# Performance work log

Measured on AMD Instinct MI355X. Metric: run time of the kernel, lower is better.

The kernel has to match this reference:

```python
import math
import jax, jax.numpy as jnp
from jax import lax
import numpy as np

D_MODEL = 1024
BATCH = 32
SEQ = 256
DEPTH = 4
DEC_BATCH = 4
DEC_SEQ = 2048
PAST_LEN = 512

GRID_W = 64
NA_HEADS = 8
NA_DH = 64
NA_ROWS = 8
NA_COLS = 16
NA_QCOL_BLOCK = 16
NA_KCOL_BLOCK = 32
DIFF_HEADS = 4
DIFF_DH = 64
RET_HEADS = 8
RET_DH = 64
RET_CHUNK = 128
LRU_WIDTH = 512
LRU_BLOCKS = 8
LRU_CONV = 4
LRU_C = 8.0
N_BRANCH = 4
BRANCH_W = 512
D_FF = 4 * D_MODEL
ROPE_BASE = 10000.0
QUERY_BLOCK = 128
EPS = 1e-6
NEG_INF = -1e30

NA_W = NA_HEADS * NA_DH
DIFF_QK_W = 2 * DIFF_HEADS * DIFF_DH
DIFF_V_W = DIFF_HEADS * 2 * DIFF_DH
RET_W = RET_HEADS * RET_DH
IN_WIDTHS = (NA_W, NA_W, NA_W, DIFF_QK_W, DIFF_QK_W, DIFF_V_W, RET_W, RET_W, RET_W, RET_W, LRU_WIDTH, LRU_WIDTH, N_BRANCH * D_MODEL)
IN_WIDTH = sum(IN_WIDTHS)


def rmsnorm(x, g):
    xf = x.astype(jnp.float32)
    y = xf * lax.rsqrt(jnp.mean(jnp.square(xf), axis=-1, keepdims=True) + EPS)
    return (y * g.astype(jnp.float32)).astype(x.dtype)


def modulation(cond, ada_w, ada_b):
    m = jax.nn.silu(cond) @ ada_w + ada_b
    return [part[:, None, :] for part in jnp.split(m, 6, axis=-1)]


def split_cols(z):
    outs = []
    start = 0
    for w in IN_WIDTHS:
        outs.append(z[..., start:start + w])
        start += w
    return outs


def split_heads(z, n_heads):
    b, t, _ = z.shape
    return z.reshape(b, t, n_heads, -1).transpose(0, 2, 1, 3)


def merge_heads(z):
    b, h, t, d = z.shape
    return z.transpose(0, 2, 1, 3).reshape(b, t, h * d)


def diff_qk_heads(z):
    b, t, _ = z.shape
    return z.reshape(b, t, 2, DIFF_HEADS, DIFF_DH).transpose(0, 2, 3, 1, 4)


def axial_angles(n, dim):
    t = jnp.arange(n)
    quarter = dim // 4
    inv = ROPE_BASE ** (-jnp.arange(quarter, dtype=jnp.float32) / quarter)
    ang_r = (t // GRID_W).astype(jnp.float32)[:, None] * inv
    ang_c = (t % GRID_W).astype(jnp.float32)[:, None] * inv
    return ang_r, ang_c


def rotate(x, ang):
    x1, x2 = jnp.split(x, 2, axis=-1)
    cos = jnp.cos(ang).astype(x.dtype)
    sin = jnp.sin(ang).astype(x.dtype)
    return jnp.concatenate([x1 * cos - x2 * sin, x2 * cos + x1 * sin], axis=-1)


def axial_rope(x, ang_r, ang_c):
    xr, xc = jnp.split(x, 2, axis=-1)
    return jnp.concatenate([rotate(xr, ang_r), rotate(xc, ang_c)], axis=-1)


def dense_attention(q, k, v):
    b, h, nq, d = q.shape
    nb = nq // QUERY_BLOCK
    scale = d ** -0.5
    qb = q.reshape(b, h, nb, QUERY_BLOCK, d).transpose(2, 0, 1, 3, 4)

    def one_block(qi):
        s = jnp.einsum('bhqd,bhkd->bhqk', qi, k).astype(jnp.float32) * scale
        p = jax.nn.softmax(s, axis=-1).astype(v.dtype)
        return jnp.einsum('bhqk,bhkd->bhqd', p, v)

    o = lax.map(one_block, qb)
    return o.transpose(1, 2, 0, 3, 4).reshape(b, h, nq, d)


def diff_attention(q, k, v, lam):
    b, _, h, nq, d = q.shape
    nb = nq // QUERY_BLOCK
    scale = d ** -0.5
    qb = q.reshape(b, 2, h, nb, QUERY_BLOCK, d).transpose(3, 0, 1, 2, 4, 5)

    def one_block(qi):
        s = jnp.einsum('bchqd,bchkd->bchqk', qi, k).astype(jnp.float32) * scale
        p = jax.nn.softmax(s, axis=-1)
        a = (p[:, 0] - lam * p[:, 1]).astype(v.dtype)
        return jnp.einsum('bhqk,bhkd->bhqd', a, v)

    o = lax.map(one_block, qb)
    return o.transpose(1, 2, 0, 3, 4).reshape(b, h, nq, v.shape[-1])


def neighbourhood_attention(q, k, v, k_ctx, v_ctx, rpb):
    b, h, n, d = q.shape
    rows = n // GRID_W
    kr = min(NA_ROWS, rows)
    ncb = GRID_W // NA_QCOL_BLOCK
    nloc = kr * NA_KCOL_BLOCK
    scale = d ** -0.5
    qcol = np.arange(GRID_W).reshape(ncb, NA_QCOL_BLOCK)
    kc0 = np.clip(np.arange(ncb) * NA_QCOL_BLOCK - NA_COLS // 2, 0, GRID_W - NA_KCOL_BLOCK)
    kcol = kc0[:, None] + np.arange(NA_KCOL_BLOCK)[None, :]
    cstart = np.clip(qcol - NA_COLS // 2, 0, GRID_W - NA_COLS)
    col_ok = jnp.asarray((kcol[:, None, :] >= cstart[:, :, None]) & (kcol[:, None, :] < cstart[:, :, None] + NA_COLS))
    dc_idx = np.clip(kcol[:, None, :] - qcol[:, :, None] + NA_COLS - 1, 0, 2 * NA_COLS - 2)
    bias_cols = rpb[:, :, dc_idx]
    kg = k.reshape(b, h, rows, GRID_W, d)
    vg = v.reshape(b, h, rows, GRID_W, d)
    qg = q.reshape(b, h, rows, ncb, NA_QCOL_BLOCK, d).transpose(2, 0, 1, 3, 4, 5)

    def one_row(args):
        r, qr = args
        rs = jnp.clip(r - kr // 2, 0, rows - kr)
        k_win = lax.dynamic_slice_in_dim(kg, rs, kr, axis=2)[:, :, :, kcol].transpose(0, 1, 3, 2, 4, 5)
        v_win = lax.dynamic_slice_in_dim(vg, rs, kr, axis=2)[:, :, :, kcol].transpose(0, 1, 3, 2, 4, 5)
        dr = rs + jnp.arange(kr) - r + NA_ROWS - 1
        bias = bias_cols[:, dr].transpose(0, 2, 3, 1, 4).astype(jnp.float32)
        s_loc = jnp.einsum('bhjqd,bhjikd->bhjqik', qr, k_win).astype(jnp.float32) * scale + bias
        s_loc = jnp.where(col_ok[:, :, None, :], s_loc, NEG_INF)
        s_ctx = jnp.einsum('bhjqd,bhpd->bhjqp', qr, k_ctx).astype(jnp.float32) * scale
        s = jnp.concatenate([s_loc.reshape(b, h, ncb, NA_QCOL_BLOCK, nloc), s_ctx], axis=-1)
        p = jax.nn.softmax(s, axis=-1).astype(v.dtype)
        o_loc = jnp.einsum('bhjqn,bhjnd->bhjqd', p[..., :nloc], v_win.reshape(b, h, ncb, nloc, d))
        o_ctx = jnp.einsum('bhjqp,bhpd->bhjqd', p[..., nloc:], v_ctx)
        return o_loc + o_ctx

    o = lax.map(one_row, (jnp.arange(rows), qg))
    return o.transpose(1, 2, 0, 3, 4, 5).reshape(b, h, n, d)


def retention_chunkwise(q, k, v, log_g, s0, include_diag):
    b, h, t, _ = q.shape
    dv = v.shape[-1]
    nc = t // RET_CHUNK
    f32 = jnp.float32
    pos = jnp.arange(RET_CHUNK, dtype=f32)
    rel = pos[:, None] - pos[None, :]
    mask = rel >= 0 if include_diag else rel > 0
    lg = log_g.astype(f32)
    dmat = jnp.where(mask, jnp.exp(jnp.where(mask, rel, 0.0) * lg[:, None, None]), 0.0)
    xi = jnp.exp((pos + 1.0) * lg[:, None])[..., None]
    zeta = jnp.exp((RET_CHUNK - 1.0 - pos) * lg[:, None])[..., None]
    g_chunk = jnp.exp(RET_CHUNK * lg)[:, None, None]

    def chunks(z):
        return z.astype(f32).reshape(b, h, nc, RET_CHUNK, -1).transpose(2, 0, 1, 3, 4)

    def step(s, qkv):
        qc, kc, vc = qkv
        inner = jnp.einsum('bhnd,bhmd->bhnm', qc, kc) * dmat
        o = jnp.einsum('bhnm,bhme->bhne', inner, vc) + jnp.einsum('bhnd,bhde->bhne', qc, s) * xi
        s = g_chunk * s + jnp.einsum('bhmd,bhme->bhde', kc * zeta, vc)
        return s, o

    s_fin, o = lax.scan(step, s0.astype(f32), (chunks(q), chunks(k), chunks(v)))
    return o.transpose(1, 2, 0, 3, 4).reshape(b, h, t, dv), s_fin


def retention_bidir(q, k, v, lg_f, lg_b, s_f0, s_b0):
    o_f, s_f = retention_chunkwise(q, k, v, lg_f, s_f0, True)
    o_b, s_b = retention_chunkwise(q[:, :, ::-1], k[:, :, ::-1], v[:, :, ::-1], lg_b, s_b0, False)
    return o_f + o_b[:, :, ::-1], s_f, s_b


def centred_dwconv(x, w, bias):
    ch = x.shape[-1]
    y = lax.conv_general_dilated(x, w[:, None, :].astype(x.dtype), window_strides=(1,),
                                 padding=[((LRU_CONV - 1) // 2, LRU_CONV // 2)],
                                 dimension_numbers=('NWC', 'WIO', 'NWC'), feature_group_count=ch)
    return y + bias


def rglru_gates(x, wa, ba, wx, bx, lam):
    b, t, w = x.shape
    xf = x.astype(jnp.float32)
    xb = xf.reshape(b, t, LRU_BLOCKS, -1)
    r = jax.nn.sigmoid(jnp.einsum('btnd,nde->btne', xb, wa.astype(jnp.float32)).reshape(b, t, w) + ba.astype(jnp.float32))
    i = jax.nn.sigmoid(jnp.einsum('btnd,nde->btne', xb, wx.astype(jnp.float32)).reshape(b, t, w) + bx.astype(jnp.float32))
    log_a = -LRU_C * r * jax.nn.softplus(-lam.astype(jnp.float32))
    a = jnp.exp(log_a)
    u = jnp.sqrt(-jnp.expm1(2.0 * log_a)) * (i * xf)
    return a, u


def linear_scan(a, u, h0):
    u = u.at[:, 0].add(a[:, 0] * h0.astype(jnp.float32))

    def combine(left, right):
        a_l, u_l = left
        a_r, u_r = right
        return a_l * a_r, a_r * u_l + u_r

    _, hs = lax.associative_scan(combine, (a, u), axis=1)
    return hs


def rglru_bidir(x, p_fwd, p_bwd, h_f0, h_b0):
    a, u = rglru_gates(x, *p_fwd)
    h_f = linear_scan(a, u, h_f0)
    a, u = rglru_gates(x[:, ::-1], *p_bwd)
    h_b = linear_scan(a, u, h_b0)
    return h_f + h_b[:, ::-1], h_f[:, -1], h_b[:, -1]


def merge_branches(ys, gate_logits, w_branch, w_out):
    y = jnp.stack(ys, axis=-2)
    proj = jnp.einsum('btkw,kwd->btkd', y, w_branch)
    g = jax.nn.sigmoid(gate_logits.reshape(gate_logits.shape[:-1] + (N_BRANCH, D_MODEL)))
    return jnp.sum(g * proj, axis=-2) @ w_out


# ... rest of the reference not shown
```

## Files before the change

kernel.hip:

```cpp
#include <hip/hip_runtime.h>
#include <hip/hip_cooperative_groups.h>
#include <cstdio>
namespace cg = cooperative_groups;

#ifndef ONE_LAUNCH
#define ONE_LAUNCH 1
#endif

typedef unsigned short bf16_t;
using bf16x8 = __attribute__((ext_vector_type(8))) short;
using bf16x4 = __attribute__((ext_vector_type(4))) short;
using f32x4 = __attribute__((ext_vector_type(4))) float;
using u32x4 = __attribute__((ext_vector_type(4))) unsigned;
#define DI __device__ __forceinline__
#define MFMA16(a, b, c) __builtin_amdgcn_mfma_f32_16x16x32_bf16((a), (b), (c), 0, 0, 0)

struct P {
  const float* in[44];
  float* out;
  char* ws;
};

constexpr int D = 1024, NCTX = 8192;
constexpr int ZLD = 4160;
// ... 598 lines not shown
                     (bf16_t*)(ws + WS_WIN) + (size_t)tc * 64 * 1024 + tr * 64, 1024, tile);
      continue;
    }
    q -= 2560;
    if (q < 512) {
      int tr = q / 16, tc = q % 16;
      transpose_tile(p.in[40] + (size_t)l * 2048 * 1024 + (size_t)tr * 64 * 1024 + tc * 64, 1024,
                     (bf16_t*)(ws + WS_WBR) + (size_t)tc * 64 * 2048 + tr * 64, 2048, tile);
      continue;
    }
    q -= 512;
    if (q < 256) {
      int tr = q / 16, tc = q % 16;
      transpose_tile(p.in[41] + (size_t)l * 1024 * 1024 + (size_t)tr * 64 * 1024 + tc * 64, 1024,
                     (bf16_t*)(ws + WS_WOUT) + (size_t)tc * 64 * 1024 + tr * 64, 1024, tile);
      continue;
    }
    q -= 256;
    if (q < 1024) {
      int tr = q / 64, tc = q % 64;
      transpose_tile(p.in[42] + (size_t)l * 1024 * 4096 + (size_t)tr * 64 * 4096 + tc * 64, 4096,
                     (bf16_t*)(ws + WS_W1) + (size_t)tc * 64 * 1024 + tr * 64, 1024, tile);
      continue;
    }
    q -= 1024;
    if (q < 1024) {
      int tr = q / 16, tc = q % 16;
      transpose_tile(p.in[43] + (size_t)l * 4096 * 1024 + (size_t)tr * 64 * 1024 + tc * 64, 1024,
                     (bf16_t*)(ws + WS_W2) + (size_t)tc * 64 * 4096 + tr * 64, 4096, tile);
      continue;
    }
    q -= 1024;
    if (q < 32) {
      int type = q >> 3, n = q & 7;
      const float* src = (type == 0 ? p.in[30] : type == 1 ? p.in[32] : type == 2 ? p.in[35] : p.in[37]) + (size_t)(l * 8 + n) * 4096;
      transpose_tile(src, 64, (bf16_t*)(ws + WS_WLRU) + (size_t)(type * 8 + n) * 4096, 64, tile);
      continue;
    }
    q -= 32;
    if (q < 256) {
      int bh = q >> 3, tr = q & 7, b = bh >> 3, h = bh & 7;
      transpose_tile(p.in[3] + ((size_t)((b * 4 + l) * 8 + h)) * 32768 + (size_t)tr * 64 * 64, 64,
                     (bf16_t*)(ws + WS_CVNA) + (size_t)bh * 32768 + tr * 64, 512, tile);
      continue;
    }
    q -= 256;
    if (q < 256) {
      int bh = q >> 4, t2 = q & 15, tr = t2 >> 1, tc = t2 & 1, b = bh >> 2, h = bh & 3;
      transpose_tile(p.in[5] + ((size_t)((b * 4 + l) * 4 + h)) * 65536 + (size_t)tr * 64 * 128 + tc * 64, 128,
                     (bf16_t*)(ws + WS_CVDF) + (size_t)bh * 65536 + (size_t)tc * 64 * 512 + tr * 64, 512, tile);
      continue;
    }
    q -= 256;
    {
      int tensor = q >> 8, b = (q >> 6) & 3, chunk = q & 63;
      const float* src = (tensor == 0 ? p.in[2] : p.in[4]) + (size_t)(b * 4 + l) * 262144 + (size_t)chunk * 4096;
      bf16_t* dst = (bf16_t*)(ws + (tensor == 0 ? WS_CKNA : WS_CKDF)) + (size_t)b * 262144 + (size_t)chunk * 4096;
#pragma unroll
      for (int i = 0; i < 4; ++i) {
        int e = (otid() + i * 256) * 4;
        float4 v = *(const float4*)(src + e);
        *(bf16x4*)(dst + e) = pack4(v.x, v.y, v.z, v.w);
      }
    }
  }
}

DI void phase_row(const P& p, int l, int mode) {
  const int tid_ = otid(), lane = tid_ & 63, wid = tid_ >> 6;
  const float* MOD = (const float*)(p.ws + WS_MOD);
  float* X = p.out;
  bf16_t* H = (bf16_t*)(p.ws + WS_H);
  const bf16_t* Y = (const bf16_t*)(p.ws + WS_Y);
  const bool from_inputs = (mode == 0 || (mode == 1 && l == 0));
  auto xsrc = [&](int r) -> const float* {
    return from_inputs ? ((r < NCTX) ? (p.in[0] + (size_t)r * D) : (p.in[1] + (size_t)(r - NCTX) * D)) : (X + (size_t)r * D);
  };
  int rb = blockIdx.x;
  if (rb >= 4096) return;
  float4 xn[4];
  bf16x4 yn[4];
  {
    const int r = rb * 4 + wid;
    const float* xs = xsrc(r);
#pragma unroll
    for (int j = 0; j < 4; ++j) xn[j] = *(const float4*)(xs + j * 256 + lane * 4);
    if (mode != 0) {
#pragma unroll
      for (int j = 0; j < 4; ++j) yn[j] = *(const bf16x4*)(Y + (size_t)r * D + j * 256 + lane * 4);
    }
  }
  for (; rb < 4096; rb += gridDim.x) {
    const int r = rb * 4 + wid;
    const int mi = r < NCTX ? 0 : 1 + ((r - NCTX) >> 11);
    float4 xv[4], yv[4];
#pragma unroll
    for (int j = 0; j < 4; ++j) { xv[j] = xn[j]; yv[j] = make_float4(bfs2f(yn[j][0]), bfs2f(yn[j][1]), bfs2f(yn[j][2]), bfs2f(yn[j][3])); }
    {
      const int rbn = (rb + (int)gridDim.x < 4096) ? rb + (int)gridDim.x : rb;
      const int rn = rbn * 4 + wid;
      const float* xs = xsrc(rn);
#pragma unroll
      for (int j = 0; j < 4; ++j) xn[j] = *(const float4*)(xs + j * 256 + lane * 4);
      if (mode != 0) {
#pragma unroll
        for (int j = 0; j < 4; ++j) yn[j] = *(const bf16x4*)(Y + (size_t)rn * D + j * 256 + lane * 4);
      }
    }
    if (mode != 0) {
      float ss = 0.f;
#pragma unroll
      for (int j = 0; j < 4; ++j) ss += yv[j].x * yv[j].x + yv[j].y * yv[j].y + yv[j].z * yv[j].z + yv[j].w * yv[j].w;
      ss = wave_sum(ss);
      const float rs = rsqrtf(ss * (1.f / 1024.f) + 1e-6f);
      const float* gpost = (mode == 1 ? p.in[15] : p.in[17]) + l * D;
      const float* gate = MOD + (size_t)(l * 5 + mi) * 6144 + (mode == 1 ? 2048 : 5120);
#pragma unroll
      for (int j = 0; j < 4; ++j) {
        float4 g = *(const float4*)(gpost + j * 256 + lane * 4);
        float4 gt = *(const float4*)(gate + j * 256 + lane * 4);
        xv[j].x += gt.x * (yv[j].x * rs * g.x);
        xv[j].y += gt.y * (yv[j].y * rs * g.y);
        xv[j].z += gt.z * (yv[j].z * rs * g.z);
        xv[j].w += gt.w * (yv[j].w * rs * g.w);
        *(float4*)(X + (size_t)r * D + j * 256 + lane * 4) = xv[j];
      }
    }
    int ln, off_sh, off_sc;
    const float* gpre;
    if (mode == 0) { ln = 0; gpre = p.in[14]; off_sh = 0; off_sc = 1024; }
    else if (mode == 1) { ln = l; gpre = p.in[16] + l * D; off_sh = 3072; off_sc = 4096; }
    else { ln = l + 1; gpre = p.in[14] + (l + 1) * D; off_sh = 0; off_sc = 1024; }
    if (ln < 4) {
      float ss = 0.f;
#pragma unroll
      for (int j = 0; j < 4; ++j) ss += xv[j].x * xv[j].x + xv[j].y * xv[j].y + xv[j].z * xv[j].z + xv[j].w * xv[j].w;
      ss = wave_sum(ss);
      const float rs = rsqrtf(ss * (1.f / 1024.f) + 1e-6f);
      const float* mrow = MOD + (size_t)(ln * 5 + mi) * 6144;
#pragma unroll
      for (int j = 0; j < 4; ++j) {
        int c = j * 256 + lane * 4;
        float4 g = *(const float4*)(gpre + c);
        float4 sc = *(const float4*)(mrow + off_sc + c);
        float4 sh = *(const float4*)(mrow + off_sh + c);
        *(bf16x4*)(H + (size_t)r * D + c) = pack4(xv[j].x * rs * g.x * (1.f + sc.x) + sh.x, xv[j].y * rs * g.y * (1.f + sc.y) + sh.y,
                                                  xv[j].z * rs * g.z * (1.f + sc.z) + sh.z, xv[j].w * rs * g.w * (1.f + sc.w) + sh.w);
      }
    }
  }
}

constexpr int ATT_BUF = 192 * LDT;
DI void qk_scores(const bf16x8 (&qf)[2], const bf16_t* sK, f32x4 (&S)[4], int fr, int fq) {
  __builtin_amdgcn_s_setprio(1);
#pragma unroll
  for (int s = 0; s < 4; ++s) {
    f32x4 z = {0.f, 0.f, 0.f, 0.f};
#pragma unroll
    for (int ks = 0; ks < 2; ++ks) {
      bf16x8 a = *(const bf16x8*)(sK + (16 * s + fr) * LDT + ks * 32 + fq * 8);
      z = MFMA16(a, qf[ks], z);
    }
    S[s] = z;
  }
  __builtin_amdgcn_s_setprio(0);
}
template <int DV>
DI void pv_step(const bf16x8 (&pb)[2], const bf16_t* sV, f32x4 (&O)[DV / 16], int fr, int fq) {
  __builtin_amdgcn_s_setprio(1);
#pragma unroll
  for (int dt = 0; dt < DV / 16; ++dt) {
#pragma unroll
    for (int s2 = 0; s2 < 2; ++s2) {
      const bf16_t* base = sV + (dt * 16 + fr) * LDT + 32 * s2 + 4 * fq;
      bf16x4 lo = *(const bf16x4*)base;
      bf16x4 hi = *(const bf16x4*)(base + 16);
      bf16x8 a = __builtin_shufflevector(lo, hi, 0, 1, 2, 3, 4, 5, 6, 7);
      O[dt] = MFMA16(a, pb[s2], O[dt]);
    }
  }
  __builtin_amdgcn_s_setprio(0);
}
template <int DV>
DI void softmax_pv(f32x4 (&S)[4], const bf16_t* sV, f32x4 (&O)[DV / 16], float& m, float& lsum, int fr, int fq) {
  float tm = -1e30f;
#pragma unroll
  for (int s = 0; s < 4; ++s)
#pragma unroll
    for (int i = 0; i < 4; ++i) tm = fmaxf(tm, S[s][i]);
  tm = xmax32(xmax16(tm));
  const float mn = fmaxf(m, tm);
  const float alpha = __builtin_amdgcn_exp2f(m - mn);
  const bool grew = mn != m;
  m = mn;
  float ps = 0.f;
#pragma unroll
  for (int s = 0; s < 4; ++s)
#pragma unroll
    for (int i = 0; i < 4; ++i) {
      float pv = __builtin_amdgcn_exp2f(S[s][i] - mn);
      S[s][i] = pv;
      ps += pv;
    }
  lsum = lsum * alpha + ps;
  if (__any(grew)) {
#pragma unroll
    for (int dt = 0; dt < DV / 16; ++dt) {
      O[dt][0] *= alpha; O[dt][1] *= alpha; O[dt][2] *= alpha; O[dt][3] *= alpha;
    }
  }
  bf16x8 pb[2];
  pb[0] = pack8(S[0], S[1]);
  pb[1] = pack8(S[2], S[3]);
  pv_step<DV>(pb, sV, O, fr, fq);
}
template <int DV, bool SOFTMAX, int TPS, class TileFn, class ScoreFn>
DI void attn_loop(int ntiles, TileFn&& tile, ScoreFn&& score, const bf16x8 (&qf)[2], f32x4 (&O)[DV / 16], float& m, float& lsum,
                  bf16_t* smem, int tid) {
  const int lane = tid & 63, fr = lane & 15, fq = lane >> 4;
  constexpr int TILE_EL = (64 + DV) * LDT, STAGE_EL = TPS * TILE_EL;
  u32x4 rkA[TPS][2], rvA[TPS][DV / 32], rkB[TPS][2], rvB[TPS][DV / 32];
  const int sr = tid >> 3, sc = (tid & 7) * 8;
  auto gload = [&](int step, u32x4 (&rk)[TPS][2], u32x4 (&rv)[TPS][DV / 32]) __attribute__((always_inline)) {
#pragma unroll
    for (int u = 0; u < TPS; ++u) {
      const bf16_t* Kg; const bf16_t* Vg; int ldk, ldv;
      tile(step * TPS + u, Kg, ldk, Vg, ldv);
#pragma unroll
      for (int i = 0; i < 2; ++i) rk[u][i] = *(const u32x4*)(Kg + (size_t)(sr + i * 32) * ldk + sc);
#pragma unroll
      for (int i = 0; i < DV / 32; ++i) rv[u][i] = *(const u32x4*)(Vg + (size_t)(sr + i * 32) * ldv + sc);
    }
  };
  auto sstore = [&](int buf, const u32x4 (&rk)[TPS][2], const u32x4 (&rv)[TPS][DV / 32]) __attribute__((always_inline)) {
#pragma unroll
    for (int u = 0; u < TPS; ++u) {
      bf16_t* sK = smem + buf * STAGE_EL + u * TILE_EL;
      bf16_t* sV = sK + 64 * LDT;
#pragma unroll
      for (int i = 0; i < 2; ++i) *(u32x4*)(sK + (sr + i * 32) * LDT + sc) = rk[u][i];
#pragma unroll
      for (int i = 0; i < DV / 32; ++i) *(u32x4*)(sV + (sr + i * 32) * LDT + sc) = rv[u][i];
    }
  };
  auto compute = [&](int buf, int step) __attribute__((always_inline)) {
#pragma unroll
    for (int u = 0; u < TPS; ++u) {
      const bf16_t* sK = smem + buf * STAGE_EL + u * TILE_EL;
      const bf16_t* sV = sK + 64 * LDT;
      f32x4 S[4];
      qk_scores(qf, sK, S, fr, fq);
      score(step * TPS + u, S);
      if (SOFTMAX) {
        softmax_pv<DV>(S, sV, O, m, lsum, fr, fq);
      } else {
        bf16x8 pb[2];
        pb[0] = pack8(S[0], S[1]);
        pb[1] = pack8(S[2], S[3]);
        pv_step<DV>(pb, sV, O, fr, fq);
      }
    }
  };
  const int nsteps = ntiles / TPS, last = nsteps - 1;
  if (TPS > 1) {
    gload(0, rkA, rvA);
    sstore(0, rkA, rvA);
    __syncthreads();
    for (int j = 0; j < nsteps; ++j) {
      gload(j + 1 < last ? j + 1 : last, rkA, rvA);
      asm volatile("" ::: "memory");
      compute(j & 1, j);
      __builtin_amdgcn_sched_barrier(0);
      sstore((j + 1) & 1, rkA, rvA);
      __syncthreads();
    }
    return;
  }
  gload(0, rkA, rvA);
  gload(last < 1 ? last : 1, rkB, rvB);
  sstore(0, rkA, rvA);
  __syncthreads();
  for (int j = 0; j < nsteps; j += 2) {
    gload(j + 2 < last ? j + 2 : last, rkA, rvA);
    asm volatile("" ::: "memory");
    compute(0, j);
    __builtin_amdgcn_sched_barrier(0);
    sstore(1, rkB, rvB);
    __syncthreads();
    if (j + 1 >= nsteps) break;
    gload(j + 3 < last ? j + 3 : last, rkB, rvB);
    asm volatile("" ::: "memory");
    compute(1, j + 1);
    __builtin_amdgcn_sched_barrier(0);
    sstore(0, rkA, rvA);
    __syncthreads();
  }
}
DI void scale_scores(f32x4 (&S)[4]) {
#pragma unroll
  for (int s = 0; s < 4; ++s) { S[s][0] *= 0.18033688f; S[s][1] *= 0.18033688f; S[s][2] *= 0.18033688f; S[s][3] *= 0.18033688f; }
}

DI void dense_item(const P& p, int b, int h, int qb, char* smem) {
  const int tid = otid(), lane = tid & 63, wid = tid >> 6, fr = lane & 15, fq = lane >> 4;
  const bf16_t* Z = (const bf16_t*)(p.ws + WS_Z);
  const bf16_t* VT = (const bf16_t*)(p.ws + WS_VTNA) + (size_t)(b * 512 + h * 64) * 256;
  bf16_t* Y4 = (bf16_t*)(p.ws + WS_Y4);
  const int rowbase = b * 256;
  const int qrow = rowbase + qb * 64 + wid * 16 + fr;
  bf16x8 qf[2];
#pragma unroll
  for (int ks = 0; ks < 2; ++ks) qf[ks] = *(const bf16x8*)(Z + (size_t)qrow * ZLD + ZC_NAQ + h * 64 + ks * 32 + fq * 8);
  f32x4 O[4];
#pragma unroll
  for (int dt = 0; dt < 4; ++dt) O[dt] = f32x4{0.f, 0.f, 0.f, 0.f};
  float m = -1e30f, lsum = 0.f;
  const bf16_t* Kb = Z + (size_t)rowbase * ZLD + ZC_NAK + h * 64;
  attn_loop<64, true, 2>(4,
      [&](int j, const bf16_t*& Kg, int& ldk, const bf16_t*& Vg, int& ldv) __attribute__((always_inline)) { Kg = Kb + (size_t)j * 64 * ZLD; ldk = ZLD; Vg = VT + j * 64; ldv = 256; },
      [&](int, f32x4 (&S)[4]) __attribute__((always_inline)) { scale_scores(S); }, qf, O, m, lsum, (bf16_t*)smem, tid);
  const float lt = xsum32(xsum16(lsum));
  const float inv = 1.f / lt;
#pragma unroll
  for (int dt = 0; dt < 4; ++dt)
    *(bf16x4*)(Y4 + (size_t)qrow * 2048 + h * 64 + dt * 16 + fq * 4) = pack4(O[dt][0] * inv, O[dt][1] * inv, O[dt][2] * inv, O[dt][3] * inv);
}

DI void na_item(const P& p, int l, int b, int h, int r, char* smem) {
  float* srpb = (float*)(smem + 73728);
  const int tid = otid(), lane = tid & 63, wid = tid >> 6, fr = lane & 15, fq = lane >> 4;
  const bf16_t* Z = (const bf16_t*)(p.ws + WS_Z);
  const bf16_t* VT = (const bf16_t*)(p.ws + WS_VTNA) + VT_LAT + (size_t)(b * 512 + h * 64) * 2048;
  const bf16_t* CK = (const bf16_t*)(p.ws + WS_CKNA) + (size_t)(b * 8 + h) * 32768;
  const bf16_t* CVT = (const bf16_t*)(p.ws + WS_CVNA) + (size_t)(b * 8 + h) * 32768;
  bf16_t* Y4 = (bf16_t*)(p.ws + WS_Y4);
  for (int i = tid; i < 465; i += 256) srpb[i] = p.in[19][(size_t)(l * 8 + h) * 465 + i];
  const int rowbase = NCTX + b * 2048;
  const int qcol = wid * 16 + fr;
  const int qrow = rowbase + r * 64 + qcol;
  bf16x8 qf[2];
#pragma unroll
  for (int ks = 0; ks < 2; ++ks) qf[ks] = *(const bf16x8*)(Z + (size_t)qrow * ZLD + ZC_NAQ + h * 64 + ks * 32 + fq * 8);
  f32x4 O[4];
#pragma unroll
  for (int dt = 0; dt < 4; ++dt) O[dt] = f32x4{0.f, 0.f, 0.f, 0.f};
  float m = -1e30f, lsum = 0.f;
  int rs = r - 4;
  rs = rs < 0 ? 0 : (rs > 24 ? 24 : rs);
  int cstart = qcol - 8;
  cstart = cstart < 0 ? 0 : (cstart > 48 ? 48 : cstart);
  const bf16_t* Kb = Z + (size_t)rowbase * ZLD + ZC_NAK + h * 64;
  attn_loop<64, true, 2>(16,
      [&](int j, const bf16_t*& Kg, int& ldk, const bf16_t*& Vg, int& ldv) __attribute__((always_inline)) {
        if (j < 8) { Kg = Kb + (size_t)(rs + j) * 64 * ZLD; ldk = ZLD; Vg = VT + (rs + j) * 64; ldv = 2048; }
        else { Kg = CK + (size_t)(j - 8) * 64 * 64; ldk = 64; Vg = CVT + (j - 8) * 64; ldv = 512; }
      },
      [&](int j, f32x4 (&S)[4]) __attribute__((always_inline)) {
        if (j < 8) {
          const int dr = rs + j - r + 7;
#pragma unroll
          for (int s = 0; s < 4; ++s)
#pragma unroll
            for (int i = 0; i < 4; ++i) {
              int kcol = s * 16 + fq * 4 + i;
              bool ok = (kcol >= cstart) && (kcol < cstart + 16);
              int dc = kcol - qcol + 15;
              dc = dc < 0 ? 0 : (dc > 30 ? 30 : dc);
              float bias = srpb[dr * 31 + dc];
              S[s][i] = ok ? (S[s][i] * 0.18033688f + bias * 1.44269504f) : -1e30f;
            }
        } else {
          scale_scores(S);
        }
      },
      qf, O, m, lsum, (bf16_t*)smem, tid);
  const float lt = xsum32(xsum16(lsum));
  const float inv = 1.f / lt;
#pragma unroll
  for (int dt = 0; dt < 4; ++dt)
    *(bf16x4*)(Y4 + (size_t)qrow * 2048 + h * 64 + dt * 16 + fq * 4) = pack4(O[dt][0] * inv, O[dt][1] * inv, O[dt][2] * inv, O[dt][3] * inv);
}

DI void diff_item(const P& p, int l, bool latent, int b, int h, int qb, char* smem) {
  const int tid = otid(), lane = tid & 63, wid = tid >> 6, fr = lane & 15, fq = lane >> 4;
  const bf16_t* Z = (const bf16_t*)(p.ws + WS_Z);
  const int T = latent ? 2048 : 256;
  const int rowbase = latent ? NCTX + b * 2048 : b * 256;
  const bf16_t* VT = (const bf16_t*)(p.ws + WS_VTDF) + (latent ? (size_t)VT_LAT + (size_t)(b * 512 + h * 128) * 2048 : (size_t)(b * 512 + h * 128) * 256);
  const bf16_t* CVT = (const bf16_t*)(p.ws + WS_CVDF) + (size_t)(b * 4 + h) * 65536;
  bf16_t* Y4 = (bf16_t*)(p.ws + WS_Y4);
  const int qrow = rowbase + qb * 64 + wid * 16 + fr;
  float d1 = p.in[20][l * 64 + lane] * p.in[21][l * 64 + lane];
  float d2 = p.in[22][l * 64 + lane] * p.in[23][l * 64 + lane];
  d1 = wave_sum(d1);
  d2 = wave_sum(d2);
  const float lam_init = 0.8f - 0.6f * expf(-0.3f * (float)l);
  const float lam = expf(d1) - expf(d2) + lam_init;
  const int nown = T >> 6;
  const int ntiles = nown + (latent ? 8 : 0);

  f32x4 O1[8];
  f32x4 O[8];
#pragma unroll 1
  for (int comp = 0; comp < 2; ++comp) {
    bf16x8 qf[2];
#pragma unroll
    for (int ks = 0; ks < 2; ++ks) qf[ks] = *(const bf16x8*)(Z + (size_t)qrow * ZLD + ZC_DFQ + comp * 256 + h * 64 + ks * 32 + fq * 8);
#pragma unroll
    for (int dt = 0; dt < 8; ++dt) O[dt] = f32x4{0.f, 0.f, 0.f, 0.f};
    float m = -1e30f, lsum = 0.f;
    const bf16_t* Kb = Z + (size_t)rowbase * ZLD + ZC_DFK + comp * 256 + h * 64;
    const bf16_t* CK = (const bf16_t*)(p.ws + WS_CKDF) + (size_t)((b * 2 + comp) * 4 + h) * 32768;
    attn_loop<128, true, 1>(ntiles,
        [&](int j, const bf16_t*& Kg, int& ldk, const bf16_t*& Vg, int& ldv) __attribute__((always_inline)) {
          if (j < nown) { Kg = Kb + (size_t)j * 64 * ZLD; ldk = ZLD; Vg = VT + j * 64; ldv = T; }
          else { Kg = CK + (size_t)(j - nown) * 64 * 64; ldk = 64; Vg = CVT + (j - nown) * 64; ldv = 512; }
        },
        [&](int, f32x4 (&S)[4]) __attribute__((always_inline)) { scale_scores(S); }, qf, O, m, lsum, (bf16_t*)smem, tid);
    const float lt = xsum32(xsum16(lsum));
    const float inv = 1.f / lt;
    if (comp == 0) {
#pragma unroll
      for (int dt = 0; dt < 8; ++dt) { O1[dt][0] = O[dt][0] * inv; O1[dt][1] = O[dt][1] * inv; O1[dt][2] = O[dt][2] * inv; O1[dt][3] = O[dt][3] * inv; }
    } else {
#pragma unroll
      for (int dt = 0; dt < 8; ++dt) {
        O[dt][0] = O1[dt][0] - lam * (O[dt][0] * inv);
        O[dt][1] = O1[dt][1] - lam * (O[dt][1] * inv);
        O[dt][2] = O1[dt][2] - lam * (O[dt][2] * inv);
        O[dt][3] = O1[dt][3] - lam * (O[dt][3] * inv);
      }
    }
  }
  float ss = 0.f;
#pragma unroll
  for (int dt = 0; dt < 8; ++dt) ss += O[dt][0] * O[dt][0] + O[dt][1] * O[dt][1] + O[dt][2] * O[dt][2] + O[dt][3] * O[dt][3];
  ss = xsum32(xsum16(ss));
  const float rsn = rsqrtf(ss * (1.f / 128.f) + 1e-6f) * (1.f - lam_init);
  const float* gn = p.in[24] + l * 128;
#pragma unroll
  for (int dt = 0; dt < 8; ++dt) {
    int dv = dt * 16 + fq * 4;
    float4 g = *(const float4*)(gn + dv);
    *(bf16x4*)(Y4 + (size_t)qrow * 2048 + 512 + h * 128 + dv) = pack4(O[dt][0] * rsn * g.x, O[dt][1] * rsn * g.y, O[dt][2] * rsn * g.z, O[dt][3] * rsn * g.w);
  }
}

DI void ret_item(const P& p, int l, bool latent, int b, int h, int qb, char* smem) {
  bf16_t* sV0 = (bf16_t*)smem + 64 * LDT;
  const int tid = otid(), lane = tid & 63, wid = tid >> 6, fr = lane & 15, fq = lane >> 4;
  const bf16_t* Z = (const bf16_t*)(p.ws + WS_Z);
  const int T = latent ? 2048 : 256;
  const int rowbase = latent ? NCTX + b * 2048 : b * 256;
  const bf16_t* VT = (const bf16_t*)(p.ws + WS_VTRT) + (latent ? (size_t)VT_LAT + (size_t)(b * 512 + h * 64) * 2048 : (size_t)(b * 512 + h * 64) * 256);
  bf16_t* Y4 = (bf16_t*)(p.ws + WS_Y4);
  const int tq = qb * 64 + wid * 16 + fr;
  const int qrow = rowbase + tq;
  const float lgf = log1pf(-expf(p.in[25][l * 8 + h]));
  const float lgb = log1pf(-expf(p.in[26][l * 8 + h]));
  bf16x8 qf[2];
#pragma unroll
  for (int ks = 0; ks < 2; ++ks) qf[ks] = *(const bf16x8*)(Z + (size_t)qrow * ZLD + ZC_RTQ + h * 64 + ks * 32 + fq * 8);
  f32x4 O[4];
#pragma unroll
  for (int dt = 0; dt < 4; ++dt) O[dt] = f32x4{0.f, 0.f, 0.f, 0.f};
  float mdummy = 0.f, ldummy = 0.f;
  const int dq = wid * 16 + fr;
  float AF[4], BF[4], AB[4], BB[4];
#pragma unroll
  for (int u = 0; u < 4; ++u) {
    AF[u] = __expf(-lgf * (float)(u * 16));
    AB[u] = __expf(lgb * (float)(u * 16));
    BF[u] = __expf(-lgf * (float)(fq * 4 + u));
    BB[u] = __expf(lgb * (float)(fq * 4 + u));
  }
  const bf16_t* Kb = Z + (size_t)rowbase * ZLD + ZC_RTK + h * 64;
  attn_loop<64, false, 2>(T >> 6,
      [&](int j, const bf16_t*& Kg, int& ldk, const bf16_t*& Vg, int& ldv) __attribute__((always_inline)) { Kg = Kb + (size_t)j * 64 * ZLD; ldk = ZLD; Vg = VT + j * 64; ldv = T; },
      [&](int j, f32x4 (&S)[4]) __attribute__((always_inline)) {
        if (j == qb) {
#pragma unroll
          for (int s = 0; s < 4; ++s)
#pragma unroll
            for (int i = 0; i < 4; ++i) {
              int tk = j * 64 + s * 16 + fq * 4 + i;
              int dd = tq - tk;
              float w = dd >= 0 ? __expf(lgf * (float)dd) : __expf(lgb * (float)(-dd));
              S[s][i] *= w;
            }
        } else if (j < qb) {
          const float qfac = __expf(lgf * (float)((qb - j) * 64 + dq));
#pragma unroll
          for (int s = 0; s < 4; ++s) {
            const float f = qfac * AF[s];
            S[s][0] *= f * BF[0]; S[s][1] *= f * BF[1]; S[s][2] *= f * BF[2]; S[s][3] *= f * BF[3];
          }
        } else {
          const float qfac = __expf(lgb * (float)((j - qb) * 64 - dq));
#pragma unroll
          for (int s = 0; s < 4; ++s) {
            const float f = qfac * AB[s];
            S[s][0] *= f * BB[0]; S[s][1] *= f * BB[1]; S[s][2] *= f * BB[2]; S[s][3] *= f * BB[3];
          }
        }
      },
      qf, O, mdummy, ldummy, (bf16_t*)smem, tid);
  if (latent) {
    for (int dir = 0; dir < 2; ++dir) {
      const float* S0 = (dir == 0 ? p.in[6] : p.in[7]) + ((size_t)((b * 4 + l) * 8 + h)) * 4096;
#pragma unroll
      for (int i = 0; i < 4; ++i) {
        int e = (tid + i * 256) * 4;
        float4 v = *(const float4*)(S0 + e);
        int dk = e >> 6, dv = e & 63;
        sV0[(dv + 0) * LDT + dk] = f2bf(v.x);
        sV0[(dv + 1) * LDT + dk] = f2bf(v.y);
        sV0[(dv + 2) * LDT + dk] = f2bf(v.z);
        sV0[(dv + 3) * LDT + dk] = f2bf(v.w);
      }
      __syncthreads();
      const float sc = dir == 0 ? __expf(lgf * (float)(tq + 1)) : __expf(lgb * (float)(T - tq));
      bf16x8 pb[2];
#pragma unroll
      for (int s2 = 0; s2 < 2; ++s2) {
        const bf16_t* qp = Z + (size_t)qrow * ZLD + ZC_RTQ + h * 64 + 32 * s2 + 4 * fq;
        bf16x4 lo = *(const bf16x4*)qp;
        bf16x4 hi = *(const bf16x4*)(qp + 16);
        f32x4 flo = {bfs2f(lo[0]) * sc, bfs2f(lo[1]) * sc, bfs2f(lo[2]) * sc, bfs2f(lo[3]) * sc};
        f32x4 fhi = {bfs2f(hi[0]) * sc, bfs2f(hi[1]) * sc, bfs2f(hi[2]) * sc, bfs2f(hi[3]) * sc};
        pb[s2] = pack8(flo, fhi);
      }
      pv_step<64>(pb, sV0, O, fr, fq);
      __syncthreads();
    }
  }
  float ss = 0.f;
#pragma unroll
  for (int dt = 0; dt < 4; ++dt) ss += O[dt][0] * O[dt][0] + O[dt][1] * O[dt][1] + O[dt][2] * O[dt][2] + O[dt][3] * O[dt][3];
  ss = xsum32(xsum16(ss));
  const float rsn = rsqrtf(ss * (1.f / 64.f) + 1e-6f);
  const float* gn = p.in[27] + l * 512 + h * 64;
#pragma unroll
  for (int dt = 0; dt < 4; ++dt) {
    int dv = dt * 16 + fq * 4;
    float4 g = *(const float4*)(gn + dv);
    bf16x4 sg = *(const bf16x4*)(Z + (size_t)qrow * ZLD + ZC_RTG + h * 64 + dv);
    *(bf16x4*)(Y4 + (size_t)qrow * 2048 + 1024 + h * 64 + dv) =
        pack4(O[dt][0] * rsn * g.x * bfs2f(sg[0]), O[dt][1] * rsn * g.y * bfs2f(sg[1]), O[dt][2] * rsn * g.z * bfs2f(sg[2]), O[dt][3] * rsn * g.w * bfs2f(sg[3]));
  }
}

DI void ret_state_item(const P& p, int l, int b, int h) {
  const int tid_ = otid(), lane = tid_ & 63, wid = tid_ >> 6, fr = lane & 15, fq = lane >> 4;
  const bf16_t* KT = (const bf16_t*)(p.ws + WS_KTRT) + (size_t)(b * 512 + h * 64) * 256;
  const bf16_t* VT = (const bf16_t*)(p.ws + WS_VTRT) + (size_t)(b * 512 + h * 64) * 256;
  const float lgf = log1pf(-expf(p.in[25][l * 8 + h]));
  const float lgb = log1pf(-expf(p.in[26][l * 8 + h]));
  f32x4 af[4], ab[4];
#pragma unroll
  for (int nt = 0; nt < 4; ++nt) { af[nt] = f32x4{0.f, 0.f, 0.f, 0.f}; ab[nt] = f32x4{0.f, 0.f, 0.f, 0.f}; }
  for (int ks = 0; ks < 8; ++ks) {
    const int t0 = ks * 32 + fq * 8;
    bf16x8 kraw = *(const bf16x8*)(KT + (size_t)(wid * 16 + fr) * 256 + t0);
    bf16x8 kf, kb;
#pragma unroll
    for (int j = 0; j < 8; ++j) {
      float kv = bfs2f(kraw[j]);
      int t = t0 + j;
      kf[j] = (short)f2bf(kv * __expf(lgf * (float)(255 - t)));
      kb[j] = (short)f2bf(kv * __expf(lgb * (float)t));
    }
#pragma unroll
    for (int nt = 0; nt < 4; ++nt) {
      bf16x8 vb = *(const bf16x8*)(VT + (size_t)(nt * 16 + fr) * 256 + t0);
      af[nt] = MFMA16(kf, vb, af[nt]);
      ab[nt] = MFMA16(kb, vb, ab[nt]);
    }
  }
  float* of = p.out + O_RF + ((size_t)((b * 4 + l) * 8 + h)) * 4096;
  float* ob = p.out + O_RB + ((size_t)((b * 4 + l) * 8 + h)) * 4096;
#pragma unroll
  for (int nt = 0; nt < 4; ++nt)
#pragma unroll
    for (int i = 0; i < 4; ++i) {
      int dk = wid * 16 + fq * 4 + i, dv = nt * 16 + fr;
      of[dk * 64 + dv] = af[nt][i];
      ob[dk * 64 + dv] = ab[nt][i];
    }
}

DI void lru_gates_item(const P& p, int l, int chunk, int n, char* smem) {
  float* XDf = (float*)smem;
  bf16_t* XDb = (bf16_t*)(XDf + 4096);
  const int tid = otid(), lane = tid & 63, wid = tid >> 6, fr = lane & 15, fq = lane >> 4;
  const int row0 = chunk * 64;
  const bool latent = row0 >= NCTX;
  const int T = latent ? 2048 : 256;
  const int tseq0 = latent ? ((row0 - NCTX) & 2047) : (row0 & 255);
  const bf16_t* Z = (const bf16_t*)(p.ws + WS_Z);
  const bf16_t* WL = (const bf16_t*)(p.ws + WS_WLRU);
  bf16_t* LA = (bf16_t*)(p.ws + WS_LA);
  bf16_t* LU = (bf16_t*)(p.ws + WS_LU);
  const int ch0 = n * 64;
  {
    const float cw0 = p.in[28][(l * 4 + 0) * 512 + ch0 + lane];
    const float cw1 = p.in[28][(l * 4 + 1) * 512 + ch0 + lane];
    const float cw2 = p.in[28][(l * 4 + 2) * 512 + ch0 + lane];
    const float cw3 = p.in[28][(l * 4 + 3) * 512 + ch0 + lane];
    const float cb = p.in[29][l * 512 + ch0 + lane];
    const bf16_t* xcol = Z + (size_t)row0 * ZLD + ZC_LRX + ch0 + lane;
    const int t0 = wid * 16;
    auto ld = [&](int tl) -> float {
      int ts = tseq0 + tl;
      return (ts < 0 || ts >= T) ? 0.f : bf2f(xcol[(ptrdiff_t)tl * ZLD]);
    };
    float xm1 = ld(t0 - 1), x0 = ld(t0), x1 = ld(t0 + 1);
#pragma unroll
    for (int i = 0; i < 16; ++i) {
      float x2 = ld(t0 + i + 2);
      float xd = cw0 * xm1 + cw1 * x0 + cw2 * x1 + cw3 * x2 + cb;
      XDf[(t0 + i) * 64 + lane] = xd;
      XDb[(t0 + i) * LDT + lane] = f2bf(xd);
      xm1 = x0; x0 = x1; x1 = x2;
    }
  }
  __syncthreads();
  bf16x8 af[2];
#pragma unroll
  for (int ks = 0; ks < 2; ++ks) af[ks] = *(const bf16x8*)(XDb + (wid * 16 + fr) * LDT + ks * 32 + fq * 8);
#pragma unroll 1
  for (int dir = 0; dir < 2; ++dir) {
    const float* bav = (dir == 0 ? p.in[31] : p.in[36]) + l * 512 + ch0;
    const float* bxv = (dir == 0 ? p.in[33] : p.in[38]) + l * 512 + ch0;
    const float* lamv = (dir == 0 ? p.in[34] : p.in[39]) + l * 512 + ch0;
#pragma unroll
    for (int et = 0; et < 4; ++et) {
      f32x4 da = {0.f, 0.f, 0.f, 0.f}, dx = {0.f, 0.f, 0.f, 0.f};
#pragma unroll
      for (int ks = 0; ks < 2; ++ks) {
        bf16x8 wa = *(const bf16x8*)(WL + (size_t)((dir * 2 + 0) * 8 + n) * 4096 + (et * 16 + fr) * 64 + ks * 32 + fq * 8);
        bf16x8 wx = *(const bf16x8*)(WL + (size_t)((dir * 2 + 1) * 8 + n) * 4096 + (et * 16 + fr) * 64 + ks * 32 + fq * 8);
        da = MFMA16(af[ks], wa, da);
        dx = MFMA16(af[ks], wx, dx);
      }
      const int e = et * 16 + fr;
      const float ba_ = bav[e], bx_ = bxv[e];
      const float sp = log1pf(expf(-lamv[e]));
      float lav[4], uv[4];
#pragma unroll
      for (int i = 0; i < 4; ++i) {
        int tl = wid * 16 + fq * 4 + i;
        float rg = sigmoidf_(da[i] + ba_);
        float ig = sigmoidf_(dx[i] + bx_);
        float la = -8.f * rg * sp;
        lav[i] = la;
        uv[i] = sqrtf(1.f - __expf(2.f * la)) * (ig * XDf[tl * 64 + e]);
      }
      const size_t idx = (size_t)dir * 8388608 + ((size_t)chunk * 512 + ch0 + e) * 64 + wid * 16 + fq * 4;
      *(bf16x4*)(LA + idx) = pack4(lav[0], lav[1], lav[2], lav[3]);
      *(bf16x4*)(LU + idx) = pack4(uv[0], uv[1], uv[2], uv[3]);
    }
  }
  __syncthreads();
}

DI void lru_scan_witem(const P& p, int l, int bglob, int g, int lane) {
  const bool latent = bglob >= 32;
  const int T = latent ? 2048 : 256;
  const int rowbase = latent ? NCTX + (bglob - 32) * 2048 : bglob * 256;
  const int chunk0 = rowbase >> 6, nch = T >> 6;
  const int ch = g * 64 + lane;
  const bf16_t* LA = (const bf16_t*)(p.ws + WS_LA);
  const bf16_t* LU = (const bf16_t*)(p.ws + WS_LU);
  bf16_t* HF = (bf16_t*)(p.ws + WS_HF);
  const bf16_t* LG = (const bf16_t*)(p.ws + WS_LG);
  bf16_t* Y4 = (bf16_t*)(p.ws + WS_Y4);
  {
    float h = latent ? p.in[8][((bglob - 32) * 4 + l) * 512 + ch] : 0.f;
    bf16x8 ca[8], cu[8], na[8], nu[8];
    {
      const size_t b0 = ((size_t)chunk0 * 512 + ch) * 64;
#pragma unroll
      for (int q = 0; q < 8; ++q) { ca[q] = *(const bf16x8*)(LA + b0 + q * 8); cu[q] = *(const bf16x8*)(LU + b0 + q * 8); }
    }
    for (int cc = 0; cc < nch; ++cc) {
      const size_t cbase = ((size_t)(chunk0 + cc) * 512 + ch) * 64;
      const int cn = (cc + 1 < nch) ? cc + 1 : cc;
      const size_t nb = ((size_t)(chunk0 + cn) * 512 + ch) * 64;
#pragma unroll
      for (int q = 0; q < 8; ++q) { na[q] = *(const bf16x8*)(LA + nb + q * 8); nu[q] = *(const bf16x8*)(LU + nb + q * 8); }
#pragma unroll
      for (int q = 0; q < 8; ++q) {
        bf16x8 ho;
#pragma unroll
        for (int j = 0; j < 8; ++j) {
          float a = __expf(bfs2f(ca[q][j]));
          h = a * h + bfs2f(cu[q][j]);
          ho[j] = (short)f2bf(h);
        }
        *(bf16x8*)(HF + cbase + q * 8) = ho;
      }
#pragma unroll
      for (int q = 0; q < 8; ++q) { ca[q] = na[q]; cu[q] = nu[q]; }
    }
    if (!latent) p.out[O_LF + (size_t)(bglob * 4 + l) * 512 + ch] = h;
  }
  {
    float h = latent ? p.in[9][((bglob - 32) * 4 + l) * 512 + ch] : 0.f;
    const bf16_t* LAb = LA + 8388608;
    const bf16_t* LUb = LU + 8388608;
    bf16x8 ca[4], cu[4], chf[4], cg_[4], na[4], nu[4], nhf[4], ng[4];
    const int nb_ = 2 * nch;
    {
      const size_t b0 = ((size_t)(chunk0 + nch - 1) * 512 + ch) * 64 + 32;
#pragma unroll
      for (int q = 0; q < 4; ++q) {
        ca[q] = *(const bf16x8*)(LAb + b0 + q * 8); cu[q] = *(const bf16x8*)(LUb + b0 + q * 8);
        chf[q] = *(const bf16x8*)(HF + b0 + q * 8); cg_[q] = *(const bf16x8*)(LG + b0 + q * 8);
      }
    }
    for (int bi = 0; bi < nb_; ++bi) {
      const int chunk = nch - 1 - (bi >> 1), half = 1 - (bi & 1);
      const int bn = (bi + 1 < nb_) ? bi + 1 : bi;
      const int chunkn = nch - 1 - (bn >> 1), halfn = 1 - (bn & 1);
      const size_t nb = ((size_t)(chunk0 + chunkn) * 512 + ch) * 64 + halfn * 32;
#pragma unroll
      for (int q = 0; q < 4; ++q) {
        na[q] = *(const bf16x8*)(LAb + nb + q * 8); nu[q] = *(const bf16x8*)(LUb + nb + q * 8);
        nhf[q] = *(const bf16x8*)(HF + nb + q * 8); ng[q] = *(const bf16x8*)(LG + nb + q * 8);
      }
      bf16_t* yrow = Y4 + (size_t)(rowbase + chunk * 64 + half * 32) * 2048 + 1536 + ch;
#pragma unroll
      for (int q = 3; q >= 0; --q) {
#pragma unroll
// ... 246 lines not shown
```

Baseline: 7.190 ms.

## Fuse both differential-attention components into one pass sharing V tiles

Differential attention used to run two full attention passes, one per q/k component, and each pass reloaded the same V tiles. Now a single loop loads K1, K2 and V per tile, runs two online softmaxes and accumulates both outputs with shared V fragments. This halves V global and shared-memory traffic and the loop overhead. In exchange it needs more registers (two sets of 8 accumulators), a larger shared-memory stage (256 rows), and a simpler double-buffer prefetch than the old deeper pipeline, which may lower occupancy.

```diff
diff --git a/kernel.hip b/kernel.hip
--- a/kernel.hip
+++ b/kernel.hip
@@ -924,6 +924,102 @@
   for (int s = 0; s < 4; ++s) { S[s][0] *= 0.18033688f; S[s][1] *= 0.18033688f; S[s][2] *= 0.18033688f; S[s][3] *= 0.18033688f; }
 }
 
+DI void softmax_only(f32x4 (&S)[4], f32x4 (&O)[8], float& m, float& lsum, bf16x8 (&pb)[2]) {
+  float tm = -1e30f;
+#pragma unroll
+  for (int s = 0; s < 4; ++s)
+#pragma unroll
+    for (int i = 0; i < 4; ++i) tm = fmaxf(tm, S[s][i]);
+  tm = xmax32(xmax16(tm));
+  const float mn = fmaxf(m, tm);
+  const float alpha = __builtin_amdgcn_exp2f(m - mn);
+  const bool grew = mn != m;
+  m = mn;
+  float ps = 0.f;
+#pragma unroll
+  for (int s = 0; s < 4; ++s)
+#pragma unroll
+    for (int i = 0; i < 4; ++i) {
+      float pv = __builtin_amdgcn_exp2f(S[s][i] - mn);
+      S[s][i] = pv;
+      ps += pv;
+    }
+  lsum = lsum * alpha + ps;
+  if (__any(grew)) {
+#pragma unroll
+    for (int dt = 0; dt < 8; ++dt) { O[dt][0] *= alpha; O[dt][1] *= alpha; O[dt][2] *= alpha; O[dt][3] *= alpha; }
+  }
+  pb[0] = pack8(S[0], S[1]);
+  pb[1] = pack8(S[2], S[3]);
+}
+template <class TileFn>
+DI void diff_loop(int ntiles, TileFn&& tile, const bf16x8 (&q1)[2], const bf16x8 (&q2)[2], f32x4 (&O1)[8], f32x4 (&O2)[8],
+                  float& m1, float& l1, float& m2, float& l2, bf16_t* smem, int tid) {
+  const int lane = tid & 63, fr = lane & 15, fq = lane >> 4;
+  constexpr int STAGE_EL = 256 * LDT;
+  u32x4 rk1[2], rk2[2], rv[4];
+  const int sr = tid >> 3, sc = (tid & 7) * 8;
+  auto gload = [&](int j) __attribute__((always_inline)) {
+    const bf16_t* K1g; const bf16_t* K2g; const bf16_t* Vg; int ldk, ldv;
+    tile(j, K1g, K2g, ldk, Vg, ldv);
+#pragma unroll
+    for (int i = 0; i < 2; ++i) {
+      rk1[i] = *(const u32x4*)(K1g + (size_t)(sr + i * 32) * ldk + sc);
+      rk2[i] = *(const u32x4*)(K2g + (size_t)(sr + i * 32) * ldk + sc);
+    }
+#pragma unroll
+    for (int i = 0; i < 4; ++i) rv[i] = *(const u32x4*)(Vg + (size_t)(sr + i * 32) * ldv + sc);
+  };
+  auto sstore = [&](int buf) __attribute__((always_inline)) {
+    bf16_t* sb = smem + buf * STAGE_EL;
+#pragma unroll
+    for (int i = 0; i < 2; ++i) {
+      *(u32x4*)(sb + (sr + i * 32) * LDT + sc) = rk1[i];
+      *(u32x4*)(sb + (64 + sr + i * 32) * LDT + sc) = rk2[i];
+    }
+#pragma unroll
+    for (int i = 0; i < 4; ++i) *(u32x4*)(sb + (128 + sr + i * 32) * LDT + sc) = rv[i];
+  };
+  const int last = ntiles - 1;
+  gload(0);
+  sstore(0);
+  __syncthreads();
+  for (int j = 0; j < ntiles; ++j) {
+    gload(j + 1 < last ? j + 1 : last);
+    asm volatile("" ::: "memory");
+    {
+      const bf16_t* sb = smem + (j & 1) * STAGE_EL;
+      const bf16_t* sV = sb + 128 * LDT;
+      f32x4 S1[4], S2[4];
+      qk_scores(q1, sb, S1, fr, fq);
+      qk_scores(q2, sb + 64 * LDT, S2, fr, fq);
+      scale_scores(S1);
+      scale_scores(S2);
+      bf16x8 pb1[2], pb2[2];
+      softmax_only(S1, O1, m1, l1, pb1);
+      softmax_only(S2, O2, m2, l2, pb2);
+      __builtin_amdgcn_s_setprio(1);
+#pragma unroll
+      for (int dt = 0; dt < 8; ++dt) {
+#pragma unroll
+        for (int s2 = 0; s2 < 2; ++s2) {
+          const bf16_t* base = sV + (dt * 16 + fr) * LDT + 32 * s2 + 4 * fq;
+          bf16x4 lo = *(const bf16x4*)base;
+          bf16x4 hi = *(const bf16x4*)(base + 16);
+          bf16x8 a = __builtin_shufflevector(lo, hi, 0, 1, 2, 3, 4, 5, 6, 7);
+          O1[dt] = MFMA16(a, pb1[s2], O1[dt]);
+          O2[dt] = MFMA16(a, pb2[s2], O2[dt]);
+        }
+      }
+      __builtin_amdgcn_s_setprio(0);
+    }
+    __builtin_amdgcn_sched_barrier(0);
+    sstore((j + 1) & 1);
+    __syncthreads();
+  }
+}
+
+
 DI void dense_item(const P& p, int b, int h, int qb, char* smem) {
   const int tid = otid(), lane = tid & 63, wid = tid >> 6, fr = lane & 15, fq = lane >> 4;
   const bf16_t* Z = (const bf16_t*)(p.ws + WS_Z);
@@ -1024,35 +1120,32 @@
 
   f32x4 O1[8];
   f32x4 O[8];
-#pragma unroll 1
-  for (int comp = 0; comp < 2; ++comp) {
-    bf16x8 qf[2];
-#pragma unroll
-    for (int ks = 0; ks < 2; ++ks) qf[ks] = *(const bf16x8*)(Z + (size_t)qrow * ZLD + ZC_DFQ + comp * 256 + h * 64 + ks * 32 + fq * 8);
-#pragma unroll
-    for (int dt = 0; dt < 8; ++dt) O[dt] = f32x4{0.f, 0.f, 0.f, 0.f};
-    float m = -1e30f, lsum = 0.f;
-    const bf16_t* Kb = Z + (size_t)rowbase * ZLD + ZC_DFK + comp * 256 + h * 64;
-    const bf16_t* CK = (const bf16_t*)(p.ws + WS_CKDF) + (size_t)((b * 2 + comp) * 4 + h) * 32768;
-    attn_loop<128, true, 1>(ntiles,
-        [&](int j, const bf16_t*& Kg, int& ldk, const bf16_t*& Vg, int& ldv) __attribute__((always_inline)) {
-          if (j < nown) { Kg = Kb + (size_t)j * 64 * ZLD; ldk = ZLD; Vg = VT + j * 64; ldv = T; }
-          else { Kg = CK + (size_t)(j - nown) * 64 * 64; ldk = 64; Vg = CVT + (j - nown) * 64; ldv = 512; }
+  {
+    bf16x8 q1[2], q2[2];
+#pragma unroll
+    for (int ks = 0; ks < 2; ++ks) {
+      q1[ks] = *(const bf16x8*)(Z + (size_t)qrow * ZLD + ZC_DFQ + h * 64 + ks * 32 + fq * 8);
+      q2[ks] = *(const bf16x8*)(Z + (size_t)qrow * ZLD + ZC_DFQ + 256 + h * 64 + ks * 32 + fq * 8);
+    }
+#pragma unroll
+    for (int dt = 0; dt < 8; ++dt) { O1[dt] = f32x4{0.f, 0.f, 0.f, 0.f}; O[dt] = f32x4{0.f, 0.f, 0.f, 0.f}; }
+    float m1 = -1e30f, l1 = 0.f, m2 = -1e30f, l2 = 0.f;
+    const bf16_t* Kb = Z + (size_t)rowbase * ZLD + ZC_DFK + h * 64;
+    const bf16_t* CK = (const bf16_t*)(p.ws + WS_CKDF) + (size_t)((b * 2) * 4 + h) * 32768;
+    diff_loop(ntiles,
+        [&](int j, const bf16_t*& K1g, const bf16_t*& K2g, int& ldk, const bf16_t*& Vg, int& ldv) __attribute__((always_inline)) {
+          if (j < nown) { K1g = Kb + (size_t)j * 64 * ZLD; K2g = K1g + 256; ldk = ZLD; Vg = VT + j * 64; ldv = T; }
+          else { K1g = CK + (size_t)(j - nown) * 64 * 64; K2g = K1g + 4 * 32768; ldk = 64; Vg = CVT + (j - nown) * 64; ldv = 512; }
         },
-        [&](int, f32x4 (&S)[4]) __attribute__((always_inline)) { scale_scores(S); }, qf, O, m, lsum, (bf16_t*)smem, tid);
-    const float lt = xsum32(xsum16(lsum));
-    const float inv = 1.f / lt;
-    if (comp == 0) {
-#pragma unroll
-      for (int dt = 0; dt < 8; ++dt) { O1[dt][0] = O[dt][0] * inv; O1[dt][1] = O[dt][1] * inv; O1[dt][2] = O[dt][2] * inv; O1[dt][3] = O[dt][3] * inv; }
-    } else {
-#pragma unroll
-      for (int dt = 0; dt < 8; ++dt) {
-        O[dt][0] = O1[dt][0] - lam * (O[dt][0] * inv);
-        O[dt][1] = O1[dt][1] - lam * (O[dt][1] * inv);
-        O[dt][2] = O1[dt][2] - lam * (O[dt][2] * inv);
-        O[dt][3] = O1[dt][3] - lam * (O[dt][3] * inv);
-      }
+        q1, q2, O1, O, m1, l1, m2, l2, (bf16_t*)smem, tid);
+    const float inv1 = 1.f / xsum32(xsum16(l1));
+    const float inv2 = lam / xsum32(xsum16(l2));
+#pragma unroll
+    for (int dt = 0; dt < 8; ++dt) {
+      O[dt][0] = O1[dt][0] * inv1 - O[dt][0] * inv2;
+      O[dt][1] = O1[dt][1] * inv1 - O[dt][1] * inv2;
+      O[dt][2] = O1[dt][2] * inv1 - O[dt][2] * inv2;
+      O[dt][3] = O1[dt][3] * inv1 - O[dt][3] * inv2;
     }
   }
   float ss = 0.f;
```

Result: no change. 7.143 ms (-0.7%).
